# Performance work log

Hardware: AMD Instinct MI355X
Metric: run time of the kernel (lower is better)

## Reference

```python
"""Bidirectional hybrid encoder trunk: DEPTH post-norm (DeepNorm) layers.

Each layer:
  z = x @ w_in  (single combined input projection, columns partitioned into
      [attention q | k | v | RG-LRU input | RG-LRU gelu gate | merge gate attn | merge gate rnn])
  branch A: banded-block sliding-window GQA (|i-j| <= 128) with partial rotary
            (first quarter of head dims, theta 5e5) and a learned per-head sink logit
  branch B: bidirectional RG-LRU (Griffin recurrent block): per-direction short
            width-4 depthwise conv (causal forward / anti-causal backward) and
            per-direction RG-LRU, directions summed, times gelu gate branch
  merge   : m = sigmoid(g_a) * (A @ w_proj_attn) + sigmoid(g_r) * (B @ w_proj_rnn)
  x <- LN(alpha * x + m @ w_out)
  channel mixer: GeGLU MLP with centred width-3 depthwise conv on the gate branch
  per-layer embedding: sigmoid(x @ w_ple_gate) * (p[i] @ w_ple)
  x <- LN(alpha * x + ffn(x) + ple)

Inputs: x (BATCH, SEQ, D_MODEL), p (DEPTH, BATCH, SEQ, 256), weights stacked over DEPTH.
Output: (BATCH, SEQ, D_MODEL).
"""
import jax, jax.numpy as jnp
from jax import lax
import numpy as np

D_MODEL = 1024
BATCH = 8
SEQ = 2048
DEPTH = 4

N_HEADS = 8
N_KV_HEADS = 2
HEAD_DIM = 128
Q_GROUP = N_HEADS // N_KV_HEADS
WINDOW = 128
BLOCK = 128
ROPE_THETA = 500000.0
ROPE_DIM = HEAD_DIM // 4
D_RNN = D_MODEL
N_RNN_BLOCKS = 4
RNN_BLOCK_W = D_RNN // N_RNN_BLOCKS
RNN_CONV_W = 4
RG_C = 8.0
D_FF = 3 * D_MODEL
FFN_CONV_W = 3
D_PLE = 256
LN_EPS = 1e-5
DN_ALPHA = (2 * DEPTH) ** 0.25
DN_BETA = (8 * DEPTH) ** -0.25

Q_WIDTH = N_HEADS * HEAD_DIM
KV_WIDTH = N_KV_HEADS * HEAD_DIM
IN_SIZES = (Q_WIDTH, KV_WIDTH, KV_WIDTH, D_RNN, D_RNN, D_MODEL, D_MODEL)
D_IN = sum(IN_SIZES)


def layer_norm(x, g, b):
    xf = x.astype(jnp.float32)
    mu = jnp.mean(xf, axis=-1, keepdims=True)
    var = jnp.mean(jnp.square(xf - mu), axis=-1, keepdims=True)
    y = (xf - mu) * lax.rsqrt(var + LN_EPS) * g.astype(jnp.float32) + b.astype(jnp.float32)
    return y.astype(x.dtype)


def rope_tables(seq_len, dtype):
    pos = jnp.arange(seq_len, dtype=jnp.float32)
    inv = ROPE_THETA ** (-jnp.arange(0, ROPE_DIM, 2, dtype=jnp.float32) / ROPE_DIM)
    ang = pos[:, None] * inv[None, :]
    return jnp.cos(ang).astype(dtype), jnp.sin(ang).astype(dtype)


def partial_rope(x, cos, sin):
    half = ROPE_DIM // 2
    x1, x2, rest = x[..., :half], x[..., half:ROPE_DIM], x[..., ROPE_DIM:]
    c = cos[None, :, None, :]
    s = sin[None, :, None, :]
    return jnp.concatenate([x1 * c - x2 * s, x2 * c + x1 * s, rest], axis=-1)


def band_blocks(t):
    bsz, s = t.shape[:2]
    nb = s // BLOCK
    tp = jnp.pad(t, ((0, 0), (BLOCK, BLOCK), (0, 0), (0, 0)))
    tb = tp.reshape(bsz, nb + 2, BLOCK, *t.shape[2:])
    return jnp.concatenate([tb[:, :-2], tb[:, 1:-1], tb[:, 2:]], axis=2)


def local_attention(q, k, v, sink):
    bsz, s = q.shape[:2]
    nb = s // BLOCK
    qb = q.reshape(bsz, nb, BLOCK, N_KV_HEADS, Q_GROUP, HEAD_DIM)
    kb = band_blocks(k)
    vb = band_blocks(v)
    logits = jnp.einsum('bnqhgd,bnkhd->bnhgqk', qb, kb,
                        preferred_element_type=jnp.float32) * (HEAD_DIM ** -0.5)
    qi = jnp.arange(BLOCK)[:, None]
    kj = jnp.arange(3 * BLOCK)[None, :]
    band = jnp.abs(kj - BLOCK - qi) <= WINDOW
    kpos = jnp.arange(nb)[:, None] * BLOCK - BLOCK + jnp.arange(3 * BLOCK)[None, :]
    in_range = (kpos >= 0) & (kpos < s)
    valid = band[None] & in_range[:, None, :]
    logits = jnp.where(valid[None, :, None, None], logits, -1e30)
    sink_col = jnp.broadcast_to(
        sink.astype(jnp.float32).reshape(1, 1, N_KV_HEADS, Q_GROUP, 1, 1),
        logits.shape[:-1] + (1,))
    probs = jax.nn.softmax(jnp.concatenate([logits, sink_col], axis=-1), axis=-1)[..., :-1]
    out = jnp.einsum('bnhgqk,bnkhd->bnqhgd', probs.astype(v.dtype), vb)
    return out.reshape(bsz, s, Q_WIDTH)


def directional_conv(x, w, b, reverse):
    kw = w.shape[0]
    s = x.shape[1]
    if reverse:
        xp = jnp.pad(x, ((0, 0), (0, kw - 1), (0, 0)))
        y = sum(w[k] * xp[:, k:k + s] for k in range(kw))
    else:
        xp = jnp.pad(x, ((0, 0), (kw - 1, 0), (0, 0)))
        y = sum(w[k] * xp[:, kw - 1 - k:kw - 1 - k + s] for k in range(kw))
    return y + b


def centred_conv(x, w, b):
    kw = w.shape[0]
    s = x.shape[1]
    pad = (kw - 1) // 2
    xp = jnp.pad(x, ((0, 0), (pad, pad), (0, 0)))
    return sum(w[k] * xp[:, k:k + s] for k in range(kw)) + b


def rg_lru(x, w_a, b_a, w_x, b_x, lam, reverse):
    bsz, s, c = x.shape
    xb = x.reshape(bsz, s, N_RNN_BLOCKS, RNN_BLOCK_W)
    gate_a = jax.nn.sigmoid(jnp.einsum('bsnc,ncd->bsnd', xb, w_a).reshape(bsz, s, c) + b_a)
    gate_x = jax.nn.sigmoid(jnp.einsum('bsnc,ncd->bsnd', xb, w_x).reshape(bsz, s, c) + b_x)
    log_a = -RG_C * gate_a.astype(jnp.float32) * jax.nn.softplus(-lam.astype(jnp.float32))
    a = jnp.exp(log_a)
    mult = jnp.sqrt(-jnp.expm1(2.0 * log_a))
    start = jnp.arange(s) == (s - 1 if reverse else 0)
    mult = jnp.where(start[None, :, None], 1.0, mult)
    u = x.astype(jnp.float32) * gate_x.astype(jnp.float32) * mult

    def combine(left, right):
        a_l, b_l = left
        a_r, b_r = right
        return a_l * a_r, a_r * b_l + b_r

    _, h = lax.associative_scan(combine, (a, u), reverse=reverse, axis=1)
    return h.astype(x.dtype)


def setup_inputs(seed: int = 0) -> dict:
    key = jax.random.key(seed)
    ks = jax.random.split(key, 32)
    f32 = jnp.float32
    L = DEPTH

    def nrm(k, shape, scale):
        return jax.random.normal(k, shape, f32) * scale

    rad = jax.random.uniform(ks[10], (L, 2, D_RNN), f32, 0.9, 0.999)
    return {
        "x": jax.random.normal(ks[0], (BATCH, SEQ, D_MODEL), f32),
        "p": jax.random.normal(ks[1], (DEPTH, BATCH, SEQ, D_PLE), f32),
        "ln_in_g": 1.0 + nrm(ks[2], (D_MODEL,), 0.02),
        "ln_in_b": nrm(ks[3], (D_MODEL,), 0.02),
        "w_in": nrm(ks[4], (L, D_MODEL, D_IN), D_MODEL ** -0.5),
        "attn_sink": nrm(ks[5], (L, N_HEADS), 0.5),
        "rnn_conv_w": nrm(ks[6], (L, 2, RNN_CONV_W, D_RNN), RNN_CONV_W ** -0.5),
        "rnn_conv_b": nrm(ks[7], (L, 2, D_RNN), 0.02),
        "rg_w_a": nrm(ks[8], (L, 2, N_RNN_BLOCKS, RNN_BLOCK_W, RNN_BLOCK_W), RNN_BLOCK_W ** -0.5),
        "rg_b_a": nrm(ks[9], (L, 2, D_RNN), 0.02),
        "rg_w_x": nrm(ks[11], (L, 2, N_RNN_BLOCKS, RNN_BLOCK_W, RNN_BLOCK_W), RNN_BLOCK_W ** -0.5),
        "rg_b_x": nrm(ks[12], (L, 2, D_RNN), 0.02),
        "rg_lambda": jnp.log(rad) - jnp.log1p(-rad),
        "w_proj_attn": nrm(ks[13], (L, Q_WIDTH, D_MODEL), Q_WIDTH ** -0.5),
        "w_proj_rnn": nrm(ks[14], (L, D_RNN, D_MODEL), D_RNN ** -0.5),
        "w_out": nrm(ks[15], (L, D_MODEL, D_MODEL), DN_BETA * D_MODEL ** -0.5),
        "ln1_g": 1.0 + nrm(ks[16], (L, D_MODEL), 0.02),
        "ln1_b": nrm(ks[17], (L, D_MODEL), 0.02),
        "w_up": nrm(ks[18], (L, D_MODEL, 2 * D_FF), D_MODEL ** -0.5),
        "ffn_conv_w": nrm(ks[19], (L, FFN_CONV_W, D_FF), FFN_CONV_W ** -0.5),
        "ffn_conv_b": nrm(ks[20], (L, D_FF), 0.02),
        "w_down": nrm(ks[21], (L, D_FF, D_MODEL), DN_BETA * D_FF ** -0.5),
        "w_ple": nrm(ks[22], (L, D_PLE, D_MODEL), DN_BETA * D_PLE ** -0.5),
        "w_ple_gate": nrm(ks[23], (L, D_MODEL, D_MODEL), D_MODEL ** -0.5),
        "ln2_g": 1.0 + nrm(ks[24], (L, D_MODEL), 0.02),
        "ln2_b": nrm(ks[25], (L, D_MODEL), 0.02),
    }


def reference(x, p, ln_in_g, ln_in_b, w_in, attn_sink, rnn_conv_w, rnn_conv_b,
              rg_w_a, rg_b_a, rg_w_x, rg_b_x, rg_lambda, w_proj_attn, w_proj_rnn,
              w_out, ln1_g, ln1_b, w_up, ffn_conv_w, ffn_conv_b, w_down,
              w_ple, w_ple_gate, ln2_g, ln2_b):
    bsz, s, _ = x.shape
    cos, sin = rope_tables(s, x.dtype)
    split_points = np.cumsum(IN_SIZES)[:-1].tolist()
    h = layer_norm(x, ln_in_g, ln_in_b)
    for i in range(DEPTH):
        z = h @ w_in[i]
        q, k, v, xr, yr, ga, gr = jnp.split(z, split_points, axis=-1)
        q = partial_rope(q.reshape(bsz, s, N_HEADS, HEAD_DIM), cos, sin)
        k = partial_rope(k.reshape(bsz, s, N_KV_HEADS, HEAD_DIM), cos, sin)
        v = v.reshape(bsz, s, N_KV_HEADS, HEAD_DIM)
        attn = local_attention(q, k, v, attn_sink[i])

        xf = directional_conv(xr, rnn_conv_w[i, 0], rnn_conv_b[i, 0], False)
        xb = directional_conv(xr, rnn_conv_w[i, 1], rnn_conv_b[i, 1], True)
        hr = (rg_lru(xf, rg_w_a[i, 0], rg_b_a[i, 0], rg_w_x[i, 0], rg_b_x[i, 0], rg_lambda[i, 0], False)
              + rg_lru(xb, rg_w_a[i, 1], rg_b_a[i, 1], rg_w_x[i, 1], rg_b_x[i, 1], rg_lambda[i, 1], True))
        rnn = hr * jax.nn.gelu(yr)

        merged = (jax.nn.sigmoid(ga) * (attn @ w_proj_attn[i])
                  + jax.nn.sigmoid(gr) * (rnn @ w_proj_rnn[i]))
        h = layer_norm(DN_ALPHA * h + merged @ w_out[i], ln1_g[i], ln1_b[i])

        gate, val = jnp.split(h @ w_up[i], 2, axis=-1)
        gate = centred_conv(gate, ffn_conv_w[i], ffn_conv_b[i])
        ffn = (jax.nn.gelu(gate) * val) @ w_down[i]
        ple = jax.nn.sigmoid(h @ w_ple_gate[i]) * (p[i] @ w_ple[i])
        h = layer_norm(DN_ALPHA * h + ffn + ple, ln2_g[i], ln2_b[i])
    return h
```

## Files before the change

kernel.hip:

```cpp
#include <hip/hip_runtime.h>
#include <hip/hip_cooperative_groups.h>
#include <cstdio>
#include <cstdint>
namespace cg = cooperative_groups;

#define LAS __attribute__((address_space(3)))
#define DI __device__ __forceinline__
typedef unsigned short bf16;
typedef short bf16x8 __attribute__((ext_vector_type(8)));
typedef float f32x4 __attribute__((ext_vector_type(4)));
typedef float f32x16 __attribute__((ext_vector_type(16)));
typedef unsigned u32x4 __attribute__((ext_vector_type(4)));
typedef unsigned u32x2 __attribute__((ext_vector_type(2)));
typedef __bf16 bf16x2_t __attribute__((ext_vector_type(2)));
typedef float f32x2_t __attribute__((ext_vector_type(2)));

constexpr int BATCH = 8, SEQ = 2048, D = 1024, DEPTH = 4, M = BATCH * SEQ;
constexpr int NH = 8, NKV = 2, HD = 128, DIN = 5632, DFF = 3072, DPLE = 256;
constexpr float LN_EPS = 1e-5f;
constexpr float DN_ALPHA = 1.6817928305074290f;
constexpr float LOG2E = 1.4426950408889634f;
constexpr float QSCALE = 0.08838834764831845f * LOG2E;

constexpr size_t MiB = 1u << 20;
// ... 362 lines not shown
            if (fr == 15) { LAS float* p = xch + ((gi * 4 + wc) * 2 + 1) * 32 + 8 * fq; *(LAS f32x4*)p = acc[ai][0][3][0]; *(LAS f32x4*)(p + 4) = acc[ai][0][3][1]; } }
        LDS_WAIT(); __builtin_amdgcn_s_barrier(); asm volatile("" ::: "memory");
        const bool seq_first = (u.pm & 7) == 0, seq_last = (u.pm & 7) == 7;
#pragma unroll
        for (int ai = 0; ai < 2; ++ai) { const int gi = 2 * ai + wr;
            float pf[8], nf[8];
#pragma unroll
            for (int e = 0; e < 8; ++e) { pf[e] = 0.f; nf[e] = 0.f; }
            if (gi > 0) { const LAS float* p = xch + (((gi - 1) * 4 + wc) * 2 + 1) * 32 + 8 * fq; const f32x4 a = *(const LAS f32x4*)p, b = *(const LAS f32x4*)(p + 4);
#pragma unroll
                for (int e = 0; e < 4; ++e) { pf[e] = a[e]; pf[e + 4] = b[e]; } }
            if (gi < 3) { const LAS float* p = xch + (((gi + 1) * 4 + wc) * 2 + 0) * 32 + 8 * fq; const f32x4 a = *(const LAS f32x4*)p, b = *(const LAS f32x4*)(p + 4);
#pragma unroll
                for (int e = 0; e < 4; ++e) { nf[e] = a[e]; nf[e + 4] = b[e]; } }
#pragma unroll
            for (int m = 0; m < 4; ++m) {
                const int row = EPI_ROW;
                float cv[8], o[8];
#pragma unroll
                for (int e = 0; e < 8; ++e) {
                    const float g = acc[ai][0][m][e >> 2][e & 3];
                    const float upn = dpp_ror1(g), dnn = dpp_ror15(g);
                    const float upe = (m > 0) ? dpp_ror1(acc[ai][0][m > 0 ? m - 1 : 0][e >> 2][e & 3]) : pf[e];
                    const float dne = (m < 3) ? dpp_ror15(acc[ai][0][m < 3 ? m + 1 : 3][e >> 2][e & 3]) : nf[e];
                    const float up = (fr == 0) ? upe : upn, dn = (fr == 15) ? dne : dnn;
                    cv[e] = bb[e] + w0[e] * up + w1[e] * g + w2[e] * dn;
                    o[e] = gelu_t(cv[e]) * acc[ai][1][m][e >> 2][e & 3];
                }
                *(u32x4*)(ACT + (size_t)row * DFF + ch0) = pack8(o);
                if (gi == 0 && m == 0 && fr == 0 && !seq_first) { float* sp = SIDE + ((size_t)u.pm * 2 + 0) * SIDE_STRIDE + ch0;
                    *(f32x4*)sp = (f32x4){cv[0], cv[1], cv[2], cv[3]}; *(f32x4*)(sp + 4) = (f32x4){cv[4], cv[5], cv[6], cv[7]};
                    *(f32x4*)(sp + DFF) = acc[ai][1][m][0]; *(f32x4*)(sp + DFF + 4) = acc[ai][1][m][1]; *(f32x4*)(sp + 2 * DFF) = acc[ai][0][m][0]; *(f32x4*)(sp + 2 * DFF + 4) = acc[ai][0][m][1]; }
                if (gi == 3 && m == 3 && fr == 15 && !seq_last) { float* sp = SIDE + ((size_t)u.pm * 2 + 1) * SIDE_STRIDE + ch0;
                    *(f32x4*)sp = (f32x4){cv[0], cv[1], cv[2], cv[3]}; *(f32x4*)(sp + 4) = (f32x4){cv[4], cv[5], cv[6], cv[7]};
                    *(f32x4*)(sp + DFF) = acc[ai][1][m][0]; *(f32x4*)(sp + DFF + 4) = acc[ai][1][m][1]; *(f32x4*)(sp + 2 * DFF) = acc[ai][0][m][0]; *(f32x4*)(sp + 2 * DFF + 4) = acc[ai][0][m][1]; }
                __builtin_amdgcn_sched_barrier(0);
            }
        }
    }
};
DI void geglu_fix(const int wid_s, bf16* ACT, const float* SIDE, const float* fw, const float* fb, int c, int G) {
    const int tid = get_tid(wid_s);
    for (int i = c * 512 + tid; i < 63 * (DFF / 4); i += G * 512) {
        const int pm = i / (DFF / 4), ch = (i % (DFF / 4)) * 4;
        if ((pm & 7) == 7) continue;
        const float* sl = SIDE + ((size_t)pm * 2 + 1) * SIDE_STRIDE + ch;
        const float* sf = SIDE + ((size_t)(pm + 1) * 2 + 0) * SIDE_STRIDE + ch;
        const f32x4 pl = *(const f32x4*)sl, vl = *(const f32x4*)(sl + DFF), gl = *(const f32x4*)(sl + 2 * DFF);
        const f32x4 pf = *(const f32x4*)sf, vf = *(const f32x4*)(sf + DFF), gf = *(const f32x4*)(sf + 2 * DFF);
        const f32x4 w0 = *(const f32x4*)(fw + ch), w2 = *(const f32x4*)(fw + 2 * DFF + ch);
        float ol[4], of[4];
#pragma unroll
        for (int e = 0; e < 4; ++e) { ol[e] = gelu_t(pl[e] + w2[e] * gf[e]) * vl[e]; of[e] = gelu_t(pf[e] + w0[e] * gl[e]) * vf[e]; }
        *(u32x2*)(ACT + (size_t)(pm * 256 + 255) * DFF + ch) = (u32x2){pk2(ol[0], ol[1]), pk2(ol[2], ol[3])};
        *(u32x2*)(ACT + (size_t)(pm * 256 + 256) * DFF + ch) = (u32x2){pk2(of[0], of[1]), pk2(of[2], of[3])};
    }
}
DI void ln_rows(const float* src, float* dstf, bf16* dstb, const float* g, const float* bt, int gw, int NGW, int lane) {
    for (int mrow = gw; mrow < M; mrow += NGW) {
        const f32x4* xr = (const f32x4*)(src + (size_t)mrow * D) + lane;
        f32x4 v[4]; float s = 0.f;
#pragma unroll
        for (int j = 0; j < 4; ++j) { v[j] = xr[64 * j]; s += (v[j].x + v[j].y) + (v[j].z + v[j].w); }
        const float mean = wave_sum(s, lane) * (1.f / D); float s2 = 0.f;
#pragma unroll
        for (int j = 0; j < 4; ++j) { v[j] = v[j] - mean; s2 += (v[j].x * v[j].x + v[j].y * v[j].y) + (v[j].z * v[j].z + v[j].w * v[j].w); }
        const float rstd = __builtin_amdgcn_rsqf(wave_sum(s2, lane) * (1.f / D) + LN_EPS);
        f32x4* of = (f32x4*)(dstf + (size_t)mrow * D) + lane; u32x2* ob = (u32x2*)(dstb + (size_t)mrow * D) + lane;
#pragma unroll
        for (int j = 0; j < 4; ++j) { const f32x4 gg = ((const f32x4*)g)[lane + 64 * j], bb = ((const f32x4*)bt)[lane + 64 * j];
            const f32x4 y = v[j] * rstd * gg + bb; of[64 * j] = y; ob[64 * j] = (u32x2){pk2(y.x, y.y), pk2(y.z, y.w)}; }
    }
}
DI void tr_item(const float* W, int N, bf16* WT, int ldt, int rowmode, int dup, LAS float* scr, int kb, int nb, int lane) {
    const int k0 = 64 * kb, n0 = 32 * nb;
#pragma unroll 8
    for (int i = 0; i < 32; ++i) { const int kk = 2 * i + (lane >> 5); scr[kk * 33 + (lane & 31)] = W[(size_t)(k0 + kk) * N + n0 + (lane & 31)]; }
    LDS_WAIT(); asm volatile("" ::: "memory");
    const int c = lane & 7;
#pragma unroll
    for (int j = 0; j < 4; ++j) { const int n = (lane >> 3) + 8 * j; const LAS float* s = scr + (8 * c) * 33 + n;
        u32x4 o; o.x = pk2(s[0 * 33], s[1 * 33]); o.y = pk2(s[2 * 33], s[3 * 33]); o.z = pk2(s[4 * 33], s[5 * 33]); o.w = pk2(s[6 * 33], s[7 * 33]);
        const int nn = n0 + n; int row;
        if (rowmode == 0) row = nn;
        else if (rowmode == 3) { const int d = nn & 127; row = (nn < 1280 && d < 32) ? (nn & ~31) + 8 * ((d & 15) >> 2) + 4 * (d >> 4) + (d & 3) : nn; }
        else row = (nn >> 7) * 256 + (rowmode - 1) * 128 + (nn & 127);
        *(u32x4*)(WT + (size_t)row * ldt + k0 + 8 * c) = o; if (dup) *(u32x4*)(WT + (size_t)row * ldt + 1024 + k0 + 8 * c) = o; }
    LDS_WAIT(); asm volatile("" ::: "memory");
}
struct InPtrs { const float* in[26]; };
typedef const __attribute__((address_space(4))) unsigned char* kptr_t;
#define INP(i) (*(const float* const __attribute__((address_space(4)))*)(kp + 8 * (i)))
enum { CJ_IN = 1, CJ_G = 2, CJ_PA = 4, CJ_PR = 8, CJ_O = 16, CJ_UP = 32, CJ_DN = 64, CJ_PLE = 128, CJ_PG = 256, CJ_P = 512, CJ_ALL = 1023 };
DI void convert_layer(kptr_t kp, unsigned char* ws, int l, int mask, LAS unsigned char* lds, int gw, int NGW, int wave, int lane) {
    LAS float* scr = (LAS float*)(lds + wave * 8448);
    bf16* Wb = (bf16*)(ws + WS_W);
    if (mask & CJ_IN) for (int r = gw; r < 16 * 176; r += NGW) tr_item(INP(4) + (size_t)l * D * DIN, DIN, Wb + W_IN, D, 3, 0, scr, r / 176, r % 176, lane);
    if (mask & CJ_G) for (int r = gw; r < 512; r += NGW) { const int x = r >> 8, rr = r & 255, g = rr >> 5, q = rr & 31;
        tr_item(INP(x ? 10 : 8) + ((size_t)l * 8 + g) * 65536, 256, Wb + W_G + (size_t)g * 512 * 256, 256, 1 + x, 0, scr, q / 8, q % 8, lane); }
    if (mask & CJ_PA) for (int r = gw; r < 512; r += NGW) tr_item(INP(13) + (size_t)l * D * D, D, Wb + W_PA, D, 0, 0, scr, r / 32, r % 32, lane);
    if (mask & CJ_PR) for (int r = gw; r < 512; r += NGW) tr_item(INP(14) + (size_t)l * D * D, D, Wb + W_PR, D, 0, 0, scr, r / 32, r % 32, lane);
    if (mask & CJ_O) for (int r = gw; r < 512; r += NGW) tr_item(INP(15) + (size_t)l * D * D, D, Wb + W_O, D, 0, 0, scr, r / 32, r % 32, lane);
    if (mask & CJ_UP) for (int r = gw; r < 16 * 192; r += NGW) { const int kb = r / 192, nb = r % 192, hf = nb >= 96;
        tr_item(INP(18) + (size_t)l * D * 2 * DFF + hf * DFF, 2 * DFF, Wb + W_UP, D, 1 + hf, 0, scr, kb, nb - hf * 96, lane); }
    if (mask & CJ_DN) for (int r = gw; r < 48 * 32; r += NGW) tr_item(INP(21) + (size_t)l * DFF * D, D, Wb + W_DN, DFF, 0, 0, scr, r / 32, r % 32, lane);
    if (mask & CJ_PLE) for (int r = gw; r < 4 * 32; r += NGW) tr_item(INP(22) + (size_t)l * DPLE * D, D, Wb + W_PLE, DPLE, 0, 0, scr, r / 32, r % 32, lane);
    if (mask & CJ_PG) for (int r = gw; r < 512; r += NGW) tr_item(INP(23) + (size_t)l * D * D, D, Wb + W_PG, D, 0, 0, scr, r / 32, r % 32, lane);
    if (mask & CJ_P) {
        const float* P = INP(1) + (size_t)l * M * DPLE; bf16* PB = (bf16*)(ws + WS_PB);
        for (size_t i = (size_t)gw * 64 + lane; i < (size_t)M * DPLE / 8; i += (size_t)NGW * 64) {
            const f32x4 a = ((const f32x4*)P)[2 * i], b = ((const f32x4*)P)[2 * i + 1];
            ((u32x4*)PB)[i] = (u32x4){pk2(a.x, a.y), pk2(a.z, a.w), pk2(b.x, b.y), pk2(b.z, b.w)};
        }
    }
}
DI void rope_table(float* rope, int gtid, int nthr) {
    for (int i = gtid; i < SEQ * 16; i += nthr) {
        const int pos = i >> 4, j = i & 15;
        const float inv = exp2f(-(float)j * (18.931568569324174f / 16.0f));
        const float ang = (float)pos * inv;
        const double rev = (double)ang * 0.15915494309189535; const float fr = (float)(rev - floor(rev));
        rope[2 * i] = __builtin_amdgcn_cosf(fr); rope[2 * i + 1] = __builtin_amdgcn_sinf(fr);
    }
}
DI void conv_phase(const int wid_s, const bf16* xr, bf16* XFB, const float* cw, const float* cb, int c, int G) {
    const int tid = get_tid(wid_s); const int cg8 = (tid & 127) * 8, sub = tid >> 7;
    for (int it = c; it < M / 32; it += G) {
        const int r0 = it * 32 + sub * 8; const int t0 = r0 & (SEQ - 1);
        u32x4 xin[14];
#pragma unroll
        for (int i = 0; i < 14; ++i) { const int t = t0 - 3 + i; xin[i] = (t >= 0 && t < SEQ) ? *(const u32x4*)(xr + (size_t)(r0 - 3 + i) * 1024 + cg8) : (u32x4){0u, 0u, 0u, 0u}; }
#pragma unroll
        for (int dir = 0; dir < 2; ++dir) {
            float w[4][8], b8[8];
#pragma unroll
            for (int k = 0; k < 4; ++k) { const f32x4 w0 = *(const f32x4*)(cw + (dir * 4 + k) * 1024 + cg8), w1 = *(const f32x4*)(cw + (dir * 4 + k) * 1024 + cg8 + 4);
                w[k][0] = w0.x; w[k][1] = w0.y; w[k][2] = w0.z; w[k][3] = w0.w; w[k][4] = w1.x; w[k][5] = w1.y; w[k][6] = w1.z; w[k][7] = w1.w; }
            { const f32x4 w0 = *(const f32x4*)(cb + dir * 1024 + cg8), w1 = *(const f32x4*)(cb + dir * 1024 + cg8 + 4);
                b8[0] = w0.x; b8[1] = w0.y; b8[2] = w0.z; b8[3] = w0.w; b8[4] = w1.x; b8[5] = w1.y; b8[6] = w1.z; b8[7] = w1.w; }
#pragma unroll
            for (int j = 0; j < 8; ++j) {
                float o[8];
#pragma unroll
                for (int e = 0; e < 8; ++e) o[e] = b8[e];
#pragma unroll
                for (int k = 0; k < 4; ++k) { float xv[8]; unpack8(xin[dir ? (j + 3 + k) : (j + 3 - k)], xv);
#pragma unroll
                    for (int e = 0; e < 8; ++e) o[e] += w[k][e] * xv[e]; }
                *(u32x4*)(XFB + ((size_t)dir * M + r0 + j) * 1024 + cg8) = pack8(o);
            }
        }
    }
}
DI void attn_phase(const int wid_s, LAS unsigned char* lds, const bf16* zq, const bf16* zk, const bf16* zv, bf16* att, const float* sink, int c, int G) {
    const int tid = get_tid(wid_s); const int w = wid_s, lane = tid & 63, l32 = lane & 31, h = lane >> 5;
    LAS unsigned char* Ks = lds;
    LAS unsigned char* Vt = lds + 34816;
    for (int L = c; L < 512; L += G) {
        const int it = (L & 7) * 64 + (L >> 3);
        const int pair = it & 1, kvh = (it >> 1) & 1, n = (it >> 2) & 15, b = it >> 6;
        const int hq = kvh * 4 + pair * 2 + (w >> 2);
        const int qrl = (w & 3) * 32 + l32;
        const size_t qrow = (size_t)b * SEQ + n * 128 + qrl;
        bf16x8 qf[8];
#pragma unroll
        for (int c8 = 0; c8 < 8; ++c8) qf[c8] = *(const bf16x8*)(zq + qrow * 1024 + hq * 128 + c8 * 16 + h * 8);
        float mrun = sink[hq] * LOG2E, lrun = 1.f;
        f32x16 o[4];
#pragma unroll
        for (int dd = 0; dd < 4; ++dd)
#pragma unroll
            for (int i = 0; i < 16; ++i) o[dd][i] = 0.f;
        for (int kc = 0; kc < 3; ++kc) {
            const int kb = n - 1 + kc; if (kb < 0 || kb > 15) continue;
            __syncthreads();
            const size_t krow0 = (size_t)b * SEQ + kb * 128;
#pragma unroll
            for (int i = 0; i < 4; ++i) { const int piece = tid + i * 512; const int r = piece >> 4, cc = piece & 15;
                const u32x4 kv = *(const u32x4*)(zk + (krow0 + r) * 256 + kvh * 128 + cc * 8);
                *(LAS u32x4*)(Ks + r * 272 + cc * 16) = kv; }
#pragma unroll
            for (int i = 0; i < 4; ++i) { const int piece = tid + i * 512; const int r = piece & 127, cc = piece >> 7;
                const u32x4 vv = *(const u32x4*)(zv + (krow0 + r) * 256 + kvh * 128 + cc * 8);
#pragma unroll
                for (int e = 0; e < 8; ++e) { const unsigned wv = vv[e >> 1]; *(LAS unsigned short*)(Vt + (cc * 8 + e) * 264 + r * 2) = (unsigned short)((e & 1) ? (wv >> 16) : (wv & 0xffffu)); } }
            __syncthreads();
            f32x16 s[4];
#pragma unroll
            for (int j = 0; j < 4; ++j) {
#pragma unroll
                for (int i = 0; i < 16; ++i) s[j][i] = 0.f;
#pragma unroll
                for (int c8 = 0; c8 < 8; ++c8) { const bf16x8 kf = *(const LAS bf16x8*)(Ks + (j * 32 + l32) * 272 + c8 * 32 + h * 16);
                    s[j] = __builtin_amdgcn_mfma_f32_32x32x16_bf16(kf, qf[c8], s[j], 0, 0, 0); }
            }
            if (kc != 1) {
                int hb = (kc == 0) ? (4 * h - qrl) : (qrl - 4 * h); asm volatile("" : "+v"(hb));
#pragma unroll
                for (int j = 0; j < 4; ++j)
#pragma unroll
                    for (int i = 0; i < 16; ++i) { const int ko = j * 32 + (i & 3) + 8 * (i >> 2); const int dlt = (kc == 0) ? (hb + ko) : (hb - ko); const unsigned t = (unsigned)(dlt >> 31);
                        s[j][i] = __uint_as_float((__float_as_uint(s[j][i]) & ~t) | (0xF149F2CAu & t)); }
            }
            float mx = -3e38f;
#pragma unroll
            for (int j = 0; j < 4; ++j)
#pragma unroll
                for (int i = 0; i < 16; ++i) mx = fmaxf(mx, s[j][i]);
            mx = fmaxf(mx, shx(mx, 32, lane));
            const float mnew = fmaxf(mrun, mx); const float alpha = __builtin_amdgcn_exp2f(mrun - mnew); mrun = mnew;
            float psum = 0.f;
#pragma unroll
            for (int j = 0; j < 4; ++j)
#pragma unroll
                for (int i = 0; i < 16; ++i) { const float p = __builtin_amdgcn_exp2f(s[j][i] - mnew); s[j][i] = p; psum += p; }
            psum += shx(psum, 32, lane);
            lrun = lrun * alpha + psum;
#pragma unroll
            for (int dd = 0; dd < 4; ++dd)
#pragma unroll
                for (int i = 0; i < 16; ++i) o[dd][i] *= alpha;
#pragma unroll
            for (int j = 0; j < 4; ++j)
#pragma unroll
                for (int s2 = 0; s2 < 2; ++s2) {
                    u32x4 pw; pw.x = pk2(s[j][8 * s2 + 0], s[j][8 * s2 + 1]); pw.y = pk2(s[j][8 * s2 + 2], s[j][8 * s2 + 3]); pw.z = pk2(s[j][8 * s2 + 4], s[j][8 * s2 + 5]); pw.w = pk2(s[j][8 * s2 + 6], s[j][8 * s2 + 7]);
                    const bf16x8 pf = __builtin_bit_cast(bf16x8, pw);
#pragma unroll
                    for (int dd = 0; dd < 4; ++dd) { const LAS unsigned char* vp = Vt + (dd * 32 + l32) * 264 + (j * 32 + 16 * s2 + 4 * h) * 2;
                        const u32x2 lo = *(const LAS u32x2*)vp, hi = *(const LAS u32x2*)(vp + 16);
                        const u32x4 vw = {lo.x, lo.y, hi.x, hi.y};
                        o[dd] = __builtin_amdgcn_mfma_f32_32x32x16_bf16(__builtin_bit_cast(bf16x8, vw), pf, o[dd], 0, 0, 0); }
                }
        }
        const float inv = __builtin_amdgcn_rcpf(lrun);
        bf16* op = att + qrow * 1024 + hq * 128;
#pragma unroll
        for (int dd = 0; dd < 4; ++dd)
#pragma unroll
            for (int i4 = 0; i4 < 4; ++i4) { const int d0 = dd * 32 + 8 * i4 + 4 * h;
                *(u32x2*)(op + d0) = (u32x2){pk2(o[dd][4 * i4] * inv, o[dd][4 * i4 + 1] * inv), pk2(o[dd][4 * i4 + 2] * inv, o[dd][4 * i4 + 3] * inv)}; }
    }
}
DI void scan_step8(const u32x4 lw, const u32x4 uw, const bool start, float (&H)[8], float (&P)[8]) {
    float la[8], ux[8]; unpack8(lw, la); unpack8(uw, ux);
#pragma unroll
    for (int e = 0; e < 8; ++e) { const float a = __builtin_amdgcn_exp2f(la[e]); const float mlt = start ? 1.f : __builtin_amdgcn_sqrtf(fmaxf(1.f - a * a, 0.f)); H[e] = a * H[e] + ux[e] * mlt; P[e] *= a; }
}
DI void scan_phase(const int wid_s, LAS unsigned char* lds, const bf16* LA, const bf16* U, const bf16* yr, bf16* HG, int c, int G) {
    const int tid = get_tid(wid_s); const int q = tid & 3, seg = tid >> 2;
    LAS float* sP = (LAS float*)lds;
    LAS float* sH = sP + 2 * 128 * 32;
    LAS float* sC = sH + 2 * 128 * 32;
    for (int L = c; L < 256; L += G) {
        const int it = (L & 7) * 32 + (L >> 3);
        const int b = it >> 5, ch = (it & 31) * 32 + q * 8;
        const size_t r0 = (size_t)b * SEQ + seg * 16;
        const bf16* laf = LA + r0 * 1024 + ch; const bf16* uxf = U + r0 * 1024 + ch;
        const bf16* lab = laf + (size_t)M * 1024; const bf16* uxb = uxf + (size_t)M * 1024;
        float Hf[8], Pf[8], Hb[8], Pb[8];
#pragma unroll
        for (int e = 0; e < 8; ++e) { Hf[e] = 0.f; Pf[e] = 1.f; Hb[e] = 0.f; Pb[e] = 1.f; }
#pragma unroll 1
        for (int j0 = 0; j0 < 16; j0 += 4) {
            u32x4 lf[4], uf[4], lb[4], ub[4];
#pragma unroll
            for (int j = 0; j < 4; ++j) { lf[j] = *(const u32x4*)(laf + (size_t)(j0 + j) * 1024); uf[j] = *(const u32x4*)(uxf + (size_t)(j0 + j) * 1024);
                lb[j] = *(const u32x4*)(lab + (size_t)(15 - j0 - j) * 1024); ub[j] = *(const u32x4*)(uxb + (size_t)(15 - j0 - j) * 1024); }
#pragma unroll
            for (int j = 0; j < 4; ++j) { scan_step8(lf[j], uf[j], (seg == 0) && (j0 + j == 0), Hf, Pf); scan_step8(lb[j], ub[j], (seg == 127) && (j0 + j == 0), Hb, Pb); }
        }
        __syncthreads();
#pragma unroll
        for (int e = 0; e < 8; ++e) { sP[(0 * 128 + seg) * 32 + q * 8 + e] = Pf[e]; sH[(0 * 128 + seg) * 32 + q * 8 + e] = Hf[e]; sP[(1 * 128 + seg) * 32 + q * 8 + e] = Pb[e]; sH[(1 * 128 + seg) * 32 + q * 8 + e] = Hb[e]; }
        __syncthreads();
        if (tid < 64) { const int dir = tid >> 5, cc = tid & 31; float C = 0.f;
            for (int s2 = 0; s2 < 128; ++s2) { const int sg = dir ? 127 - s2 : s2; sC[(dir * 128 + sg) * 32 + cc] = C; C = sP[(dir * 128 + sg) * 32 + cc] * C + sH[(dir * 128 + sg) * 32 + cc]; } }
        __syncthreads();
#pragma unroll
        for (int e = 0; e < 8; ++e) { Hf[e] = sC[(0 * 128 + seg) * 32 + q * 8 + e]; Hb[e] = sC[(1 * 128 + seg) * 32 + q * 8 + e]; }
        unsigned hfp[16][4];
#pragma unroll
        for (int j0 = 0; j0 < 16; j0 += 4) {
            u32x4 lf[4], uf[4];
#pragma unroll
            for (int j = 0; j < 4; ++j) { lf[j] = *(const u32x4*)(laf + (size_t)(j0 + j) * 1024); uf[j] = *(const u32x4*)(uxf + (size_t)(j0 + j) * 1024); }
#pragma unroll
            for (int j = 0; j < 4; ++j) { scan_step8(lf[j], uf[j], (seg == 0) && (j0 + j == 0), Hf, Pf);
                hfp[j0 + j][0] = pk2(Hf[0], Hf[1]); hfp[j0 + j][1] = pk2(Hf[2], Hf[3]); hfp[j0 + j][2] = pk2(Hf[4], Hf[5]); hfp[j0 + j][3] = pk2(Hf[6], Hf[7]); }
            __builtin_amdgcn_sched_barrier(0);
        }
        const bf16* yp = yr + r0 * 1024 + ch; bf16* hp = HG + r0 * 1024 + ch;
#pragma unroll
        for (int j0 = 0; j0 < 16; j0 += 4) {
            u32x4 lb[4], ub[4], yv[4];
#pragma unroll
            for (int j = 0; j < 4; ++j) { const int tt = 15 - j0 - j; lb[j] = *(const u32x4*)(lab + (size_t)tt * 1024); ub[j] = *(const u32x4*)(uxb + (size_t)tt * 1024); yv[j] = *(const u32x4*)(yp + (size_t)tt * 1024); }
#pragma unroll
            for (int j = 0; j < 4; ++j) { const int tt = 15 - j0 - j; scan_step8(lb[j], ub[j], (seg == 127) && (j0 + j == 0), Hb, Pb);
                float y[8], o[8]; unpack8(yv[j], y);
                const float hf[8] = {bflo(hfp[tt][0]), bfhi(hfp[tt][0]), bflo(hfp[tt][1]), bfhi(hfp[tt][1]), bflo(hfp[tt][2]), bfhi(hfp[tt][2]), bflo(hfp[tt][3]), bfhi(hfp[tt][3])};
#pragma unroll
                for (int e = 0; e < 8; ++e) o[e] = (hf[e] + Hb[e]) * gelu_t(y[e]);
                *(u32x4*)(hp + (size_t)tt * 1024) = pack8(o); }
            __builtin_amdgcn_sched_barrier(0);
        }
    }
}
#define XB_TMO      128
#define XB_XCNT(j)  (256  + 64 * (j))
#define XB_XSUB(j)  (1280 + 64 * (j))
#define XB_XGEN(j)  (2304 + 64 * (j))
#define XB_TOP      3328
#define XB_TOPGEN   3392
#define XCD_BAR_WORDS 3456
#define XB_SPIN_CAP (1u << 18)

__device__ __forceinline__ unsigned xb_ld(unsigned* p)              { return __hip_atomic_load(p, __ATOMIC_RELAXED, __HIP_MEMORY_SCOPE_AGENT); }
__device__ __forceinline__ unsigned xb_add(unsigned* p, unsigned v) { return __hip_atomic_fetch_add(p, v, __ATOMIC_RELAXED, __HIP_MEMORY_SCOPE_AGENT); }
__device__ __forceinline__ unsigned xb_xcc_id() { return (unsigned)__builtin_amdgcn_s_getreg((3 << 11) | 20) & 0xFu; }
#define XB_SPIN(cond, bar) do { unsigned _sp = 0; while (cond) { __builtin_amdgcn_s_sleep(1); \
    if ((++_sp & 255u) == 0u) { if (xb_ld(&(bar)[XB_TMO])) break; if (_sp > XB_SPIN_CAP) { atomicAdd(&(bar)[XB_TMO], 1u); break; } } } } while (0)

struct XcdBarrier {
    unsigned* bar; unsigned x;
    volatile LAS unsigned* st;
};

__device__ __forceinline__ XcdBarrier xcd_barrier_post(unsigned* bar, volatile LAS unsigned* st, int tid) {
    XcdBarrier b; b.bar = bar; b.x = xb_xcc_id(); b.st = st;
    if (tid == 0) (void)xb_add(&bar[XB_XCNT(b.x)], 1u);
    return b;
}
__device__ __forceinline__ void xcd_barrier_complete(unsigned* bar, unsigned x, unsigned& nloc, unsigned& nx) {
    const unsigned G = gridDim.x * gridDim.y * gridDim.z;
    unsigned sum, cnt, mine, sp = 0u;
    for (;;) {
        sum = 0u; cnt = 0u; mine = 0u;
#pragma unroll
        for (unsigned j = 0; j < 16; ++j) { const unsigned c = xb_ld(&bar[XB_XCNT(j)]); sum += c; cnt += (c > 0u) ? 1u : 0u; mine = (j == x) ? c : mine; }
        if (sum == G) break;
        __builtin_amdgcn_s_sleep(1);
        if ((++sp & 255u) == 0u) { if (xb_ld(&bar[XB_TMO])) break; if (sp > XB_SPIN_CAP) { atomicAdd(&bar[XB_TMO], 1u); break; } }
    }
    nloc = mine > 0u ? mine : 1u; nx = cnt > 0u ? cnt : 1u;
}

__device__ __forceinline__ void xcd_barrier(const XcdBarrier& b, int tid) {
    asm volatile("s_waitcnt vmcnt(0)" ::: "memory");
    __syncthreads();
    if (tid == 0) {
        unsigned* bar = b.bar;
        __builtin_amdgcn_s_waitcnt(0);
        unsigned nloc = b.st[0], nx = b.st[1];
        if (nloc == 0u) { xcd_barrier_complete(bar, b.x, nloc, nx); b.st[0] = nloc; b.st[1] = nx; }
        const unsigned old = xb_add(&bar[XB_XSUB(b.x)], 1u);
        const unsigned gen = old / nloc;
        if (old + 1u == (gen + 1u) * nloc) {
            __builtin_amdgcn_fence(__ATOMIC_RELEASE, "agent");
            asm volatile("s_waitcnt vmcnt(0)" ::: "memory");
            const unsigned og = xb_add(&bar[XB_TOP], 1u);
            const unsigned tg = og / nx;
            if (og + 1u == (tg + 1u) * nx) xb_add(&bar[XB_TOPGEN], 1u);
            else XB_SPIN(xb_ld(&bar[XB_TOPGEN]) == tg, bar);
            __builtin_amdgcn_fence(__ATOMIC_ACQUIRE, "agent");
            xb_add(&bar[XB_XGEN(b.x)], 1u);
            asm volatile("s_waitcnt vmcnt(0)" ::: "memory");
        } else {
            XB_SPIN(xb_ld(&bar[XB_XGEN(b.x)]) == gen, bar);
            __builtin_amdgcn_fence(__ATOMIC_ACQUIRE, "agent");
            asm volatile("s_waitcnt vmcnt(0)" ::: "memory");
        }
    }
    __syncthreads();
}

struct Args { InPtrs I; float* out; unsigned char* ws; int ph_lo, ph_hi; };
#ifndef ONLY
#define ONLY -1
#endif
#define CASE_ON(n) if constexpr (ONLY < 0 || ONLY == (n))
#ifndef PROBE_K
#define PROBE_K -1
#endif
constexpr int PH_PER_LAYER = 9 + (PROBE_K >= 0 ? 1 : 0), N_PHASES = 1 + DEPTH * PH_PER_LAYER;

__global__ void __launch_bounds__(512, 2) fwd_kernel(Args args) {
    extern __shared__ __attribute__((aligned(16))) unsigned char lds_raw[];
    LAS unsigned char* lds = (LAS unsigned char*)lds_raw;
    cg::grid_group grid = cg::this_grid();
    const int wid_s = __builtin_amdgcn_readfirstlane((int)threadIdx.x >> 6);
    XcdBarrier bar;
    {
        const int tid0 = get_tid(wid_s);
        unsigned* barw = (unsigned*)(args.ws + WS_BAR);
        volatile LAS unsigned* st = (volatile LAS unsigned*)(lds + 131072 + 64);
        if (blockIdx.x == 0) { for (int i = tid0; i < XCD_BAR_WORDS; i += 512) __hip_atomic_store(barw + i, 0u, __ATOMIC_RELAXED, __HIP_MEMORY_SCOPE_AGENT);
            unsigned* cw = (unsigned*)(args.ws + WS_CNT); for (int i = tid0; i < CNT_WORDS; i += 512) __hip_atomic_store(cw + i, 0u, __ATOMIC_RELAXED, __HIP_MEMORY_SCOPE_AGENT); }
        if (tid0 < 2) st[tid0] = 0u;
        __syncthreads();
        grid.sync();
        bar = xcd_barrier_post(barw, st, tid0);
    }
    for (int ph = args.ph_lo; ph < args.ph_hi; ++ph) {
        kptr_t kp = (kptr_t)__builtin_amdgcn_kernarg_segment_ptr(); asm volatile("" : "+s"(kp));
        float* trunk = *(float* const __attribute__((address_space(4)))*)(kp + 208);
        unsigned char* ws = *(unsigned char* const __attribute__((address_space(4)))*)(kp + 216);
        const int wave = wid_s;
        int G = gridDim.x, c = blockIdx.x; asm volatile("" : "+s"(G), "+s"(c));
        const int gw = c * 8 + wave, NGW = G * 8;
        float* rope = (float*)(ws + WS_ROPE);
        bf16* Wb = (bf16*)(ws + WS_W); bf16* PB = (bf16*)(ws + WS_PB); bf16* HB = (bf16*)(ws + WS_HB); bf16* Z = (bf16*)(ws + WS_Z);
        bf16* ATT = (bf16*)(ws + WS_ATT); bf16* XFB = (bf16*)(ws + WS_XFB); bf16* UB = (bf16*)(ws + WS_EXTRA); bf16* T = (bf16*)(ws + WS_EXTRA);
        bf16* LAb = Z; bf16* HG = XFB; bf16* ACT = Z; float* SIDE = (float*)(ws + WS_ATT);
        if (ph > args.ph_lo) { xcd_barrier(bar, get_tid(wid_s));
#ifdef PROBE_SYNC2
            xcd_barrier(bar, get_tid(wid_s));
#endif
        }
        if (ph == 0) { CASE_ON(100) {
            const int tid = get_tid(wid_s), lane = tid & 63;
            convert_layer(kp, ws, 0, CJ_ALL, lds, gw, NGW, wave, lane);
            ln_rows(INP(0), trunk, HB, INP(2), INP(3), gw, NGW, lane);
            rope_table(rope, c * 512 + tid, G * 512); }
            continue;
        }
        const int l = (ph - 1) / PH_PER_LAYER; int k = (ph - 1) % PH_PER_LAYER; if (PROBE_K >= 0 && k == 9) k = PROBE_K;
        switch (k) {
        case 0: CASE_ON(0) {
#ifndef PROBE_LITE
#define PROBE_LITE 0
#endif
            const bool rerun = (ph - 1) % PH_PER_LAYER == 9;
            if (l > 0 && c >= 128 && !rerun) convert_layer(kp, ws, l, CJ_ALL & ~CJ_IN, lds, (c - 128) * 8 + wave, 128 * 8, wave, get_tid(wid_s) & 63);
            __syncthreads();
            pg8::TileOrder S; S.init(M, DIN, G, c, HB, D, Wb + W_IN, D);
            EpiIn E{Z, rope, rerun ? PROBE_LITE : 0};
            pg8::gemm_phase(lds, wid_s, D, D, S, E);
        } break;
        case 1: CASE_ON(1) {
            attn_phase(wid_s, lds, Z + Z_Q, Z + Z_K, Z + Z_V, ATT, INP(5) + l * NH, c, G);
            conv_phase(wid_s, Z + Z_XR, XFB, INP(6) + (size_t)l * 2 * 4 * D, INP(7) + (size_t)l * 2 * D, c, G);
            __syncthreads();
            if (l + 1 < DEPTH) convert_layer(kp, ws, l + 1, CJ_IN, lds, gw, NGW, wave, get_tid(wid_s) & 63);
        } break;
        case 2: CASE_ON(2) {
            pg8::GateOrder S{G, c, (const char*)XFB, (const char*)(Wb + W_G)};
            EpiGate E{XFB, LAb, UB, INP(9) + (size_t)l * 2 * D, INP(11) + (size_t)l * 2 * D, INP(12) + (size_t)l * 2 * D};
            pg8::gemm_phase(lds, wid_s, 256, 1024, S, E);
        } break;
        case 3: CASE_ON(3) {
            scan_phase(wid_s, lds, LAb, UB, Z + Z_GY, HG, c, G);
        } break;
        case 4: CASE_ON(4) {
            { pg8::TileOrder S; S.init(M, D, G, c, ATT, D, Wb + W_PA, D); EpiX<EP_PA> E{T, nullptr, Z + Z_SA, nullptr}; pg8::gemm_phase(lds, wid_s, D, D, S, E); }
            { pg8::TileOrder S; S.init(M, D, G, c, HG, D, Wb + W_PR, D); EpiX<EP_PR> E{T, nullptr, Z + Z_SR, HB}; pg8::gemm_phase(lds, wid_s, D, D, S, E); }
        } break;
        case 5: CASE_ON(5) {
            pg8::TileOrder S; S.init(M, D, G, c, HB, D, Wb + W_O, D);
            EpiLn E{trunk, HB, INP(16) + (size_t)l * D, INP(17) + (size_t)l * D, (unsigned long long*)(ws + WS_ATT + 16 * MiB), (unsigned*)(ws + WS_CNT) + (2 * l) * 1024, DN_ALPHA};
            pg8::gemm_phase(lds, wid_s, D, D, S, E);
        } break;
        case 6: CASE_ON(6) {
            pg8::TileOrder S; S.init(M, 2 * DFF, G, c, HB, D, Wb + W_UP, D);
            EpiUpG E{ACT, SIDE, INP(19) + (size_t)l * 3 * DFF, INP(20) + (size_t)l * DFF, (LAS float*)(lds + 131072 + 1024)};
            pg8::gemm_phase(lds, wid_s, D, D, S, E);
        } break;
        case 7: CASE_ON(7) {
            geglu_fix(wid_s, ACT, SIDE, INP(19) + (size_t)l * 3 * DFF, INP(20) + (size_t)l * DFF, c, G);
            { pg8::TileOrder S; S.init(M, D, G, c, PB, DPLE, Wb + W_PLE, DPLE); EpiX<EP_PLE1> E{T, nullptr, nullptr, nullptr}; pg8::gemm_phase(lds, wid_s, DPLE, DPLE, S, E); }
            { pg8::TileOrder S; S.init(M, D, G, c, HB, D, Wb + W_PG, D); EpiX<EP_PLE2> E{T, trunk, nullptr, nullptr}; pg8::gemm_phase(lds, wid_s, D, D, S, E); }
        } break;
        case 8: CASE_ON(8) {
            pg8::TileOrder S; S.init(M, D, G, c, ACT, DFF, Wb + W_DN, DFF);
            EpiLn E{trunk, HB, INP(24) + (size_t)l * D, INP(25) + (size_t)l * D, (unsigned long long*)(ws + WS_ATT + 16 * MiB), (unsigned*)(ws + WS_CNT) + (2 * l + 1) * 1024, 1.f};
            pg8::gemm_phase(lds, wid_s, DFF, DFF, S, E);
        } break;
        }
    }
}

extern "C" void kernel_launch(void* const* d_in, const int* in_sizes, int n_in, void* d_out, int out_size, void* d_ws, size_t ws_size, hipStream_t stream) {
    static int grid = 0;
    if (grid == 0) {
        if (n_in != 26 || out_size != M * D || ws_size < WS_END) { fprintf(stderr, "kernel_launch: unexpected sizes n_in %d out %d ws %zu\n", n_in, out_size, ws_size); grid = -1; return; }
        int dev = 0, cus = 0, per_cu = 0;
        hipGetDevice(&dev); hipDeviceGetAttribute(&cus, hipDeviceAttributeMultiprocessorCount, dev);
        if (hipFuncSetAttribute((const void*)fwd_kernel, hipFuncAttributeMaxDynamicSharedMemorySize, LDS_BYTES) != hipSuccess) { fprintf(stderr, "kernel_launch: hipFuncSetAttribute failed\n"); grid = -1; return; }
        hipOccupancyMaxActiveBlocksPerMultiprocessor(&per_cu, (const void*)fwd_kernel, 512, LDS_BYTES);
        (void)hipGetLastError();
        if (per_cu < 1) per_cu = 1;
        grid = cus * 1;
        if (grid > 256) grid = 256;
        if (grid != 256) { fprintf(stderr, "kernel_launch: needs a 256-CU device (one 256x256 unit per workgroup in the fused-LayerNorm phases)\n"); grid = -1; return; }
        fprintf(stderr, "kernel_launch: cus %d per_cu %d grid %d ws %zu\n", cus, per_cu, grid, ws_size);
    }
    if (grid < 0) return;
    Args a{};
    for (int i = 0; i < 26; ++i) a.I.in[i] = (const float*)d_in[i];
    a.out = (float*)d_out; a.ws = (unsigned char*)d_ws; a.ph_lo = 0; a.ph_hi = N_PHASES;
    void* kargs[] = {&a};
    hipError_t e = hipLaunchCooperativeKernel((const void*)fwd_kernel, dim3(grid), dim3(512), kargs, LDS_BYTES, stream);
    if (e != hipSuccess) fprintf(stderr, "kernel_launch: cooperative launch failed: %s\n", hipGetErrorString(e));
}
```

Before: 3.942 ms.

## Prefetch attention K/V tiles, double-buffer scan loads, parallelize carry scan

The attention phase now loads the next K/V block into registers while the current block is computed, hiding global-load latency behind MFMA work. Q fragments are reloaded for each key block to free registers for this. The RG-LRU scan gets double-buffered register loads in all three passes. The serial 128-step cross-segment carry, which ran on 64 threads, becomes a two-level grouped scan across all threads. Layer-0 weight conversion of non-input weights moves from phase 0 into the first GEMM phase on the spare blocks, overlapping it with compute. The risks are higher register pressure, which may lower occupancy, and added LDS use.

Measured after the change: 3.897 ms. Within noise of the previous version (-1.1%).

```diff
diff --git a/kernel.hip b/kernel.hip
--- a/kernel.hip
+++ b/kernel.hip
@@ -538,19 +538,30 @@
         }
     }
 }
+struct AttStep { int L, kc; };
+DI bool att_valid(const AttStep& st) { if (st.L >= 512) return false; const int it = (st.L & 7) * 64 + (st.L >> 3); const int n = (it >> 2) & 15; const int kb = n - 1 + st.kc; return kb >= 0 && kb <= 15; }
+DI AttStep att_next(AttStep st, int G) { for (int guard = 0; guard < 8; ++guard) { if (++st.kc > 2) { st.kc = 0; st.L += G; } if (st.L >= 512 || att_valid(st)) break; } return st; }
+DI void att_fetch(const AttStep& st, const bf16* zk, const bf16* zv, int tid, u32x4 (&kreg)[4], u32x4 (&vreg)[4]) {
+    const int it = (st.L & 7) * 64 + (st.L >> 3); const int kvh = (it >> 1) & 1, n = (it >> 2) & 15, b = it >> 6;
+    const size_t krow0 = (size_t)b * SEQ + (size_t)(n - 1 + st.kc) * 128;
+#pragma unroll
+    for (int i = 0; i < 4; ++i) { const int piece = tid + i * 512; kreg[i] = *(const u32x4*)(zk + (krow0 + (piece >> 4)) * 256 + kvh * 128 + (piece & 15) * 8); }
+#pragma unroll
+    for (int i = 0; i < 4; ++i) { const int piece = tid + i * 512; vreg[i] = *(const u32x4*)(zv + (krow0 + (piece & 127)) * 256 + kvh * 128 + (piece >> 7) * 8); }
+}
 DI void attn_phase(const int wid_s, LAS unsigned char* lds, const bf16* zq, const bf16* zk, const bf16* zv, bf16* att, const float* sink, int c, int G) {
     const int tid = get_tid(wid_s); const int w = wid_s, lane = tid & 63, l32 = lane & 31, h = lane >> 5;
     LAS unsigned char* Ks = lds;
     LAS unsigned char* Vt = lds + 34816;
+    u32x4 kreg[4], vreg[4];
+    AttStep cur{c, -1}; cur = att_next(cur, G);
+    if (cur.L < 512) att_fetch(cur, zk, zv, tid, kreg, vreg);
     for (int L = c; L < 512; L += G) {
         const int it = (L & 7) * 64 + (L >> 3);
         const int pair = it & 1, kvh = (it >> 1) & 1, n = (it >> 2) & 15, b = it >> 6;
         const int hq = kvh * 4 + pair * 2 + (w >> 2);
         const int qrl = (w & 3) * 32 + l32;
         const size_t qrow = (size_t)b * SEQ + n * 128 + qrl;
-        bf16x8 qf[8];
-#pragma unroll
-        for (int c8 = 0; c8 < 8; ++c8) qf[c8] = *(const bf16x8*)(zq + qrow * 1024 + hq * 128 + c8 * 16 + h * 8);
         float mrun = sink[hq] * LOG2E, lrun = 1.f;
         f32x16 o[4];
 #pragma unroll
@@ -559,17 +570,18 @@
             for (int i = 0; i < 16; ++i) o[dd][i] = 0.f;
         for (int kc = 0; kc < 3; ++kc) {
             const int kb = n - 1 + kc; if (kb < 0 || kb > 15) continue;
+            bf16x8 qf[8];
+#pragma unroll
+            for (int c8 = 0; c8 < 8; ++c8) qf[c8] = *(const bf16x8*)(zq + qrow * 1024 + hq * 128 + c8 * 16 + h * 8);
             __syncthreads();
-            const size_t krow0 = (size_t)b * SEQ + kb * 128;
-#pragma unroll
-            for (int i = 0; i < 4; ++i) { const int piece = tid + i * 512; const int r = piece >> 4, cc = piece & 15;
-                const u32x4 kv = *(const u32x4*)(zk + (krow0 + r) * 256 + kvh * 128 + cc * 8);
-                *(LAS u32x4*)(Ks + r * 272 + cc * 16) = kv; }
+#pragma unroll
+            for (int i = 0; i < 4; ++i) { const int piece = tid + i * 512; *(LAS u32x4*)(Ks + (piece >> 4) * 272 + (piece & 15) * 16) = kreg[i]; }
 #pragma unroll
             for (int i = 0; i < 4; ++i) { const int piece = tid + i * 512; const int r = piece & 127, cc = piece >> 7;
-                const u32x4 vv = *(const u32x4*)(zv + (krow0 + r) * 256 + kvh * 128 + cc * 8);
-#pragma unroll
-                for (int e = 0; e < 8; ++e) { const unsigned wv = vv[e >> 1]; *(LAS unsigned short*)(Vt + (cc * 8 + e) * 264 + r * 2) = (unsigned short)((e & 1) ? (wv >> 16) : (wv & 0xffffu)); } }
+#pragma unroll
+                for (int e = 0; e < 8; ++e) { const unsigned wv = vreg[i][e >> 1]; *(LAS unsigned short*)(Vt + (cc * 8 + e) * 264 + r * 2) = (unsigned short)((e & 1) ? (wv >> 16) : (wv & 0xffffu)); } }
+            cur = att_next(cur, G);
+            if (cur.L < 512) att_fetch(cur, zk, zv, tid, kreg, vreg);
             __syncthreads();
             f32x16 s[4];
 #pragma unroll
@@ -638,59 +650,74 @@
     LAS float* sP = (LAS float*)lds;
     LAS float* sH = sP + 2 * 128 * 32;
     LAS float* sC = sH + 2 * 128 * 32;
+    LAS float* gP = sC + 2 * 128 * 32;
+    LAS float* gH = gP + 8 * 64;
     for (int L = c; L < 256; L += G) {
         const int it = (L & 7) * 32 + (L >> 3);
         const int b = it >> 5, ch = (it & 31) * 32 + q * 8;
         const size_t r0 = (size_t)b * SEQ + seg * 16;
         const bf16* laf = LA + r0 * 1024 + ch; const bf16* uxf = U + r0 * 1024 + ch;
         const bf16* lab = laf + (size_t)M * 1024; const bf16* uxb = uxf + (size_t)M * 1024;
+        const bf16* yp = yr + r0 * 1024 + ch; bf16* hp = HG + r0 * 1024 + ch;
         float Hf[8], Pf[8], Hb[8], Pb[8];
 #pragma unroll
         for (int e = 0; e < 8; ++e) { Hf[e] = 0.f; Pf[e] = 1.f; Hb[e] = 0.f; Pb[e] = 1.f; }
-#pragma unroll 1
-        for (int j0 = 0; j0 < 16; j0 += 4) {
-            u32x4 lf[4], uf[4], lb[4], ub[4];
-#pragma unroll
-            for (int j = 0; j < 4; ++j) { lf[j] = *(const u32x4*)(laf + (size_t)(j0 + j) * 1024); uf[j] = *(const u32x4*)(uxf + (size_t)(j0 + j) * 1024);
-                lb[j] = *(const u32x4*)(lab + (size_t)(15 - j0 - j) * 1024); ub[j] = *(const u32x4*)(uxb + (size_t)(15 - j0 - j) * 1024); }
-#pragma unroll
-            for (int j = 0; j < 4; ++j) { scan_step8(lf[j], uf[j], (seg == 0) && (j0 + j == 0), Hf, Pf); scan_step8(lb[j], ub[j], (seg == 127) && (j0 + j == 0), Hb, Pb); }
-        }
+        u32x4 lf[2][4], uf[2][4], lb[2][4], ub[2][4];
+#define SC_LOAD1(bi, j0) _Pragma("unroll") for (int j = 0; j < 4; ++j) { lf[bi][j] = *(const u32x4*)(laf + (size_t)((j0) + j) * 1024); uf[bi][j] = *(const u32x4*)(uxf + (size_t)((j0) + j) * 1024); \
+            lb[bi][j] = *(const u32x4*)(lab + (size_t)(15 - (j0) - j) * 1024); ub[bi][j] = *(const u32x4*)(uxb + (size_t)(15 - (j0) - j) * 1024); }
+        SC_LOAD1(0, 0)
+#pragma unroll
+        for (int ck = 0; ck < 4; ++ck) {
+            if (ck < 3) { SC_LOAD1((ck + 1) & 1, 4 * (ck + 1)) }
+#pragma unroll
+            for (int j = 0; j < 4; ++j) { scan_step8(lf[ck & 1][j], uf[ck & 1][j], (seg == 0) && (4 * ck + j == 0), Hf, Pf); scan_step8(lb[ck & 1][j], ub[ck & 1][j], (seg == 127) && (4 * ck + j == 0), Hb, Pb); }
+            __builtin_amdgcn_sched_barrier(0);
+        }
+        u32x4 yv[2][2];
+#define SC_LOADF(bi, j0) _Pragma("unroll") for (int j = 0; j < 2; ++j) { lf[bi][j] = *(const u32x4*)(laf + (size_t)((j0) + j) * 1024); uf[bi][j] = *(const u32x4*)(uxf + (size_t)((j0) + j) * 1024); }
+#define SC_LOADB(bi, j0) _Pragma("unroll") for (int j = 0; j < 2; ++j) { lb[bi][j] = *(const u32x4*)(lab + (size_t)(15 - (j0) - j) * 1024); ub[bi][j] = *(const u32x4*)(uxb + (size_t)(15 - (j0) - j) * 1024); yv[bi][j] = *(const u32x4*)(yp + (size_t)(15 - (j0) - j) * 1024); }
+        SC_LOADF(0, 0)
         __syncthreads();
 #pragma unroll
         for (int e = 0; e < 8; ++e) { sP[(0 * 128 + seg) * 32 + q * 8 + e] = Pf[e]; sH[(0 * 128 + seg) * 32 + q * 8 + e] = Hf[e]; sP[(1 * 128 + seg) * 32 + q * 8 + e] = Pb[e]; sH[(1 * 128 + seg) * 32 + q * 8 + e] = Hb[e]; }
         __syncthreads();
-        if (tid < 64) { const int dir = tid >> 5, cc = tid & 31; float C = 0.f;
-            for (int s2 = 0; s2 < 128; ++s2) { const int sg = dir ? 127 - s2 : s2; sC[(dir * 128 + sg) * 32 + cc] = C; C = sP[(dir * 128 + sg) * 32 + cc] * C + sH[(dir * 128 + sg) * 32 + cc]; } }
+        {
+            const int cc = tid & 31, dir = (tid >> 5) & 1, grp = tid >> 6;
+            float Cg = 0.f, Pg = 1.f;
+            for (int s2 = 0; s2 < 16; ++s2) { const int so = grp * 16 + s2, sg = dir ? 127 - so : so; const float p = sP[(dir * 128 + sg) * 32 + cc], h = sH[(dir * 128 + sg) * 32 + cc]; Cg = p * Cg + h; Pg *= p; }
+            gP[grp * 64 + (tid & 63)] = Pg; gH[grp * 64 + (tid & 63)] = Cg;
+            __syncthreads();
+            float C = 0.f;
+            for (int g2 = 0; g2 < grp; ++g2) C = gP[g2 * 64 + (tid & 63)] * C + gH[g2 * 64 + (tid & 63)];
+            for (int s2 = 0; s2 < 16; ++s2) { const int so = grp * 16 + s2, sg = dir ? 127 - so : so; sC[(dir * 128 + sg) * 32 + cc] = C; C = sP[(dir * 128 + sg) * 32 + cc] * C + sH[(dir * 128 + sg) * 32 + cc]; }
+        }
         __syncthreads();
 #pragma unroll
         for (int e = 0; e < 8; ++e) { Hf[e] = sC[(0 * 128 + seg) * 32 + q * 8 + e]; Hb[e] = sC[(1 * 128 + seg) * 32 + q * 8 + e]; }
         unsigned hfp[16][4];
 #pragma unroll
-        for (int j0 = 0; j0 < 16; j0 += 4) {
-            u32x4 lf[4], uf[4];
-#pragma unroll
-            for (int j = 0; j < 4; ++j) { lf[j] = *(const u32x4*)(laf + (size_t)(j0 + j) * 1024); uf[j] = *(const u32x4*)(uxf + (size_t)(j0 + j) * 1024); }
-#pragma unroll
-            for (int j = 0; j < 4; ++j) { scan_step8(lf[j], uf[j], (seg == 0) && (j0 + j == 0), Hf, Pf);
-                hfp[j0 + j][0] = pk2(Hf[0], Hf[1]); hfp[j0 + j][1] = pk2(Hf[2], Hf[3]); hfp[j0 + j][2] = pk2(Hf[4], Hf[5]); hfp[j0 + j][3] = pk2(Hf[6], Hf[7]); }
+        for (int ck = 0; ck < 8; ++ck) {
+            if (ck < 7) { SC_LOADF((ck + 1) & 1, 2 * (ck + 1)) } else { SC_LOADB(0, 0) }
+#pragma unroll
+            for (int j = 0; j < 2; ++j) { scan_step8(lf[ck & 1][j], uf[ck & 1][j], (seg == 0) && (2 * ck + j == 0), Hf, Pf);
+                hfp[2 * ck + j][0] = pk2(Hf[0], Hf[1]); hfp[2 * ck + j][1] = pk2(Hf[2], Hf[3]); hfp[2 * ck + j][2] = pk2(Hf[4], Hf[5]); hfp[2 * ck + j][3] = pk2(Hf[6], Hf[7]); }
             __builtin_amdgcn_sched_barrier(0);
         }
-        const bf16* yp = yr + r0 * 1024 + ch; bf16* hp = HG + r0 * 1024 + ch;
-#pragma unroll
-        for (int j0 = 0; j0 < 16; j0 += 4) {
-            u32x4 lb[4], ub[4], yv[4];
-#pragma unroll
-            for (int j = 0; j < 4; ++j) { const int tt = 15 - j0 - j; lb[j] = *(const u32x4*)(lab + (size_t)tt * 1024); ub[j] = *(const u32x4*)(uxb + (size_t)tt * 1024); yv[j] = *(const u32x4*)(yp + (size_t)tt * 1024); }
-#pragma unroll
-            for (int j = 0; j < 4; ++j) { const int tt = 15 - j0 - j; scan_step8(lb[j], ub[j], (seg == 127) && (j0 + j == 0), Hb, Pb);
-                float y[8], o[8]; unpack8(yv[j], y);
+#pragma unroll
+        for (int ck = 0; ck < 8; ++ck) {
+            if (ck < 7) { SC_LOADB((ck + 1) & 1, 2 * (ck + 1)) }
+#pragma unroll
+            for (int j = 0; j < 2; ++j) { const int tt = 15 - 2 * ck - j; scan_step8(lb[ck & 1][j], ub[ck & 1][j], (seg == 127) && (2 * ck + j == 0), Hb, Pb);
+                float y[8], o[8]; unpack8(yv[ck & 1][j], y);
                 const float hf[8] = {bflo(hfp[tt][0]), bfhi(hfp[tt][0]), bflo(hfp[tt][1]), bfhi(hfp[tt][1]), bflo(hfp[tt][2]), bfhi(hfp[tt][2]), bflo(hfp[tt][3]), bfhi(hfp[tt][3])};
 #pragma unroll
                 for (int e = 0; e < 8; ++e) o[e] = (hf[e] + Hb[e]) * gelu_t(y[e]);
                 *(u32x4*)(hp + (size_t)tt * 1024) = pack8(o); }
             __builtin_amdgcn_sched_barrier(0);
         }
+#undef SC_LOAD1
+#undef SC_LOADF
+#undef SC_LOADB
     }
 }
 #define XB_TMO      128
@@ -806,7 +833,7 @@
         }
         if (ph == 0) { CASE_ON(100) {
             const int tid = get_tid(wid_s), lane = tid & 63;
-            convert_layer(kp, ws, 0, CJ_ALL, lds, gw, NGW, wave, lane);
+            convert_layer(kp, ws, 0, CJ_IN, lds, gw, NGW, wave, lane);
             ln_rows(INP(0), trunk, HB, INP(2), INP(3), gw, NGW, lane);
             rope_table(rope, c * 512 + tid, G * 512); }
             continue;
@@ -818,7 +845,7 @@
 #define PROBE_LITE 0
 #endif
             const bool rerun = (ph - 1) % PH_PER_LAYER == 9;
-            if (l > 0 && c >= 128 && !rerun) convert_layer(kp, ws, l, CJ_ALL & ~CJ_IN, lds, (c - 128) * 8 + wave, 128 * 8, wave, get_tid(wid_s) & 63);
+            if (c >= 128 && !rerun) convert_layer(kp, ws, l, CJ_ALL & ~CJ_IN, lds, (c - 128) * 8 + wave, 128 * 8, wave, get_tid(wid_s) & 63);
             __syncthreads();
             pg8::TileOrder S; S.init(M, DIN, G, c, HB, D, Wb + W_IN, D);
             EpiIn E{Z, rope, rerun ? PROBE_LITE : 0};
```
